# Optimization experiments

Measured on AMD Instinct MI355X. Metric: run time of the kernel, lower is better.

## Reference

```python
"""Hybrid interleaved decoder trunk: 4 layers alternating multi-head latent attention (MLA,
DeepSeek-V3 style, decoupled rotary key) and a Griffin/Hawk recurrent block (RG-LRU), each
followed by a dense squared-ReLU MLP. Every sub-layer uses sandwich RMSNorm (pre + post);
the post-normed output is added to the residual stream.

Inputs:  x (BATCH, SEQ, D_MODEL) float32, positions (BATCH, SEQ) int32, per-layer weights.
Output:  (BATCH, SEQ, D_MODEL).
"""
import math
import jax, jax.numpy as jnp
from jax import lax

D_MODEL = 1024
BATCH = 2
SEQ = 16384
DEPTH = 4

N_MIXERS = 2
N_MLA = (DEPTH + 1) // 2
N_LRU = DEPTH // 2

MLA_HEADS = 8
QK_NOPE_DIM = 128
QK_ROPE_DIM = 64
V_HEAD_DIM = 128
Q_LORA_RANK = 384
KV_LORA_RANK = 256
ROPE_THETA = 10000.0
Q_BLOCK = 128
ATTN_SCALE = 1.0 / math.sqrt(QK_NOPE_DIM + QK_ROPE_DIM)

LRU_WIDTH = D_MODEL
LRU_BLOCKS = 8
LRU_BLOCK_SIZE = LRU_WIDTH // LRU_BLOCKS
CONV_WIDTH = 4
LRU_C = 8.0

FFN_HIDDEN = 4 * D_MODEL
NORM_EPS = 1e-6


def _rmsnorm(x, g):
    x32 = x.astype(jnp.float32)
    y = x32 * lax.rsqrt(jnp.mean(x32 * x32, axis=-1, keepdims=True) + NORM_EPS)
    return (y * g.astype(jnp.float32)).astype(x.dtype)


def _rotary(x, cos, sin):
    half = x.shape[-1] // 2
    x1, x2 = x[..., :half], x[..., half:]
    return jnp.concatenate([x1 * cos - x2 * sin, x2 * cos + x1 * sin], axis=-1)


def _mla(h, positions, w_in, q_norm, kv_norm, w_uq, w_ukv, w_o):
    B, S, _ = h.shape
    H = MLA_HEADS
    proj = h @ w_in
    c_q = _rmsnorm(proj[..., :Q_LORA_RANK], q_norm)
    c_kv = _rmsnorm(proj[..., Q_LORA_RANK:Q_LORA_RANK + KV_LORA_RANK], kv_norm)
    k_rope = proj[..., Q_LORA_RANK + KV_LORA_RANK:]
    q = (c_q @ w_uq).reshape(B, S, H, QK_NOPE_DIM + QK_ROPE_DIM)
    q_nope, q_rope = q[..., :QK_NOPE_DIM], q[..., QK_NOPE_DIM:]
    kv = (c_kv @ w_ukv).reshape(B, S, H, QK_NOPE_DIM + V_HEAD_DIM)
    k_nope, v = kv[..., :QK_NOPE_DIM], kv[..., QK_NOPE_DIM:]

    inv_freq = ROPE_THETA ** (-jnp.arange(0, QK_ROPE_DIM, 2, dtype=jnp.float32) / QK_ROPE_DIM)
    ang = positions.astype(jnp.float32)[..., None] * inv_freq
    cos, sin = jnp.cos(ang).astype(h.dtype), jnp.sin(ang).astype(h.dtype)
    q_rope = _rotary(q_rope, cos[:, :, None, :], sin[:, :, None, :])
    k_rope = _rotary(k_rope, cos, sin)

    nqb = S // Q_BLOCK
    qn_b = q_nope.reshape(B, nqb, Q_BLOCK, H, QK_NOPE_DIM).transpose(1, 0, 2, 3, 4)
    qr_b = q_rope.reshape(B, nqb, Q_BLOCK, H, QK_ROPE_DIM).transpose(1, 0, 2, 3, 4)
    kpos = jnp.arange(S)

    def attend(args):
        qn, qr, blk = args
        s = (jnp.einsum('bqhd,bkhd->bhqk', qn, k_nope)
             + jnp.einsum('bqhr,bkr->bhqk', qr, k_rope)).astype(jnp.float32) * ATTN_SCALE
        qpos = blk * Q_BLOCK + jnp.arange(Q_BLOCK)
        s = jnp.where(kpos[None, :] <= qpos[:, None], s, -jnp.inf)
        p = jax.nn.softmax(s, axis=-1).astype(v.dtype)
        return jnp.einsum('bhqk,bkhd->bqhd', p, v)

    o = lax.map(attend, (qn_b, qr_b, jnp.arange(nqb)))
    o = o.transpose(1, 0, 2, 3, 4).reshape(B, S, H * V_HEAD_DIM)
    return o @ w_o


def _rglru_block(h, w_in, conv_w, conv_b, w_a, b_a, w_x, b_x, lam, w_out):
    B, S, _ = h.shape
    proj = h @ w_in
    gate = jax.nn.gelu(proj[..., :LRU_WIDTH], approximate=True)
    rec = proj[..., LRU_WIDTH:]
    xp = jnp.pad(rec, ((0, 0), (CONV_WIDTH - 1, 0), (0, 0)))
    xc = conv_b + sum(xp[:, k:k + S] * conv_w[k] for k in range(CONV_WIDTH))
    xc32 = xc.astype(jnp.float32)
    xb = xc32.reshape(B, S, LRU_BLOCKS, LRU_BLOCK_SIZE)
    r = jax.nn.sigmoid(jnp.einsum('bsnc,ncd->bsnd', xb, w_a.astype(jnp.float32)).reshape(B, S, LRU_WIDTH)
                       + b_a.astype(jnp.float32))
    i = jax.nn.sigmoid(jnp.einsum('bsnc,ncd->bsnd', xb, w_x.astype(jnp.float32)).reshape(B, S, LRU_WIDTH)
                       + b_x.astype(jnp.float32))
    log_a = -LRU_C * r * jax.nn.softplus(-lam.astype(jnp.float32))
    a = jnp.exp(log_a)
    b = jnp.sqrt(-jnp.expm1(2.0 * log_a)) * (i * xc32)

    def combine(left, right):
        a1, b1 = left
        a2, b2 = right
        return a1 * a2, a2 * b1 + b2

    _, hs = lax.associative_scan(combine, (a, b), axis=1)
    return (gate * hs.astype(h.dtype)) @ w_out


def _sq_relu_mlp(h, w_up, w_down):
    u = jax.nn.relu(h @ w_up)
    return (u * u) @ w_down


def setup_inputs(seed: int = 0) -> dict:
    key = jax.random.key(seed)
    ks = jax.random.split(key, 24)
    f32 = jnp.float32

    def nrm(k, shape, fan_in):
        return jax.random.normal(k, shape, f32) * (fan_in ** -0.5)

    def gain(k, shape):
        return 1.0 + 0.05 * jax.random.normal(k, shape, f32)

    x = jax.random.normal(ks[0], (BATCH, SEQ, D_MODEL), f32)
    positions = jnp.broadcast_to(jnp.arange(SEQ, dtype=jnp.int32), (BATCH, SEQ))
    mla_in = Q_LORA_RANK + KV_LORA_RANK + QK_ROPE_DIM
    u = jax.random.uniform(ks[14], (N_LRU, LRU_WIDTH), f32, 0.9, 0.999)
    s0 = u ** (1.0 / LRU_C)
    lam = jnp.log(s0) - jnp.log1p(-s0)
    return {
        "x": x,
        "positions": positions,
        "mix_pre_norm": gain(ks[1], (DEPTH, D_MODEL)),
        "mix_post_norm": gain(ks[2], (DEPTH, D_MODEL)),
        "ffn_pre_norm": gain(ks[3], (DEPTH, D_MODEL)),
        "ffn_post_norm": gain(ks[4], (DEPTH, D_MODEL)),
        "mla_w_in": nrm(ks[5], (N_MLA, D_MODEL, mla_in), D_MODEL),
        "mla_q_norm": gain(ks[6], (N_MLA, Q_LORA_RANK)),
        "mla_kv_norm": gain(ks[7], (N_MLA, KV_LORA_RANK)),
        "mla_w_uq": nrm(ks[8], (N_MLA, Q_LORA_RANK, MLA_HEADS * (QK_NOPE_DIM + QK_ROPE_DIM)), Q_LORA_RANK),
        "mla_w_ukv": nrm(ks[9], (N_MLA, KV_LORA_RANK, MLA_HEADS * (QK_NOPE_DIM + V_HEAD_DIM)), KV_LORA_RANK),
        "mla_w_o": nrm(ks[10], (N_MLA, MLA_HEADS * V_HEAD_DIM, D_MODEL), MLA_HEADS * V_HEAD_DIM),
        "lru_w_in": nrm(ks[11], (N_LRU, D_MODEL, 2 * LRU_WIDTH), D_MODEL),
        "lru_conv_w": nrm(ks[12], (N_LRU, CONV_WIDTH, LRU_WIDTH), CONV_WIDTH),
        "lru_conv_b": 0.01 * jax.random.normal(ks[13], (N_LRU, LRU_WIDTH), f32),
        "lru_w_a": nrm(ks[15], (N_LRU, LRU_BLOCKS, LRU_BLOCK_SIZE, LRU_BLOCK_SIZE), LRU_BLOCK_SIZE),
        "lru_b_a": 0.01 * jax.random.normal(ks[16], (N_LRU, LRU_WIDTH), f32),
        "lru_w_x": nrm(ks[17], (N_LRU, LRU_BLOCKS, LRU_BLOCK_SIZE, LRU_BLOCK_SIZE), LRU_BLOCK_SIZE),
        "lru_b_x": 0.01 * jax.random.normal(ks[18], (N_LRU, LRU_WIDTH), f32),
        "lru_lambda": lam,
        "lru_w_out": nrm(ks[19], (N_LRU, LRU_WIDTH, D_MODEL), LRU_WIDTH),
        "ffn_w_up": nrm(ks[20], (DEPTH, D_MODEL, FFN_HIDDEN), D_MODEL),
        "ffn_w_down": nrm(ks[21], (DEPTH, FFN_HIDDEN, D_MODEL), FFN_HIDDEN),
    }


def reference(x, positions, mix_pre_norm, mix_post_norm, ffn_pre_norm, ffn_post_norm,
              mla_w_in, mla_q_norm, mla_kv_norm, mla_w_uq, mla_w_ukv, mla_w_o,
              lru_w_in, lru_conv_w, lru_conv_b, lru_w_a, lru_b_a, lru_w_x, lru_b_x,
              lru_lambda, lru_w_out, ffn_w_up, ffn_w_down):
    for layer in range(DEPTH):
        j = layer // N_MIXERS
        hn = _rmsnorm(x, mix_pre_norm[layer])
        if layer % N_MIXERS == 0:
            y = _mla(hn, positions, mla_w_in[j], mla_q_norm[j], mla_kv_norm[j],
                     mla_w_uq[j], mla_w_ukv[j], mla_w_o[j])
        else:
            y = _rglru_block(hn, lru_w_in[j], lru_conv_w[j], lru_conv_b[j], lru_w_a[j], lru_b_a[j],
                             lru_w_x[j], lru_b_x[j], lru_lambda[j], lru_w_out[j])
        x = x + _rmsnorm(y, mix_post_norm[layer])
        hn = _rmsnorm(x, ffn_pre_norm[layer])
        y = _sq_relu_mlp(hn, ffn_w_up[layer], ffn_w_down[layer])
        x = x + _rmsnorm(y, ffn_post_norm[layer])
    return x
```

## Files before the change

### kernel.hip

```cpp
#include <hip/hip_runtime.h>
#include <hip/hip_bf16.h>
#include <hip/hip_cooperative_groups.h>
#include <cstdio>
#include <cstdint>
namespace cg = cooperative_groups;

__device__ __forceinline__ float xor1f(float v)  { return __int_as_float(__builtin_amdgcn_mov_dpp(__float_as_int(v), 0xB1, 0xF, 0xF, false)); }
__device__ __forceinline__ float xor2f(float v)  { return __int_as_float(__builtin_amdgcn_mov_dpp(__float_as_int(v), 0x4E, 0xF, 0xF, false)); }
__device__ __forceinline__ float xor4f(float v)  { return __int_as_float(__builtin_amdgcn_ds_swizzle(__float_as_int(v), 0x101F)); }
__device__ __forceinline__ float xor8f(float v)  { return __int_as_float(__builtin_amdgcn_ds_swizzle(__float_as_int(v), 0x201F)); }
__device__ __forceinline__ float xor16f(float v) { return __int_as_float(__builtin_amdgcn_ds_swizzle(__float_as_int(v), 0x401F)); }
__device__ __forceinline__ float sum32f(float v) { auto rr = __builtin_amdgcn_permlane32_swap(__float_as_uint(v), __float_as_uint(v), false, false); return __uint_as_float(rr[0]) + __uint_as_float(rr[1]); }
__device__ __forceinline__ int lane_id_fresh() { int l; asm volatile("v_mbcnt_lo_u32_b32 %0, -1, 0\n\tv_mbcnt_hi_u32_b32 %0, -1, %0" : "=v"(l)); return l; }
namespace pg8 {
#define PG8_LAS __attribute__((address_space(3)))
typedef unsigned short bf16_t;
typedef short bf16x8 __attribute__((ext_vector_type(8)));
typedef float f32x4 __attribute__((ext_vector_type(4)));
typedef unsigned u32x4 __attribute__((ext_vector_type(4)));
constexpr int BM = 256, BK = 64, HALF = 128, HTB = HALF * BK * 2  , STAGE_BYTES = 8 * HTB, NXCD = 8, WGM = 8;

__host__ __device__ __forceinline__ int lds_byte(int r, int c) { const int st = (r >> 4) * 2 + (c >> 5), rr = r & 15, cc = c & 31, ob = rr * 64 + cc * 2; return st * 1024 + (ob ^ (((ob >> 9) & 1) << 5)); }
__host__ __device__ __forceinline__ void stage_rc(int b, int& R, int& C) { const int st = b / 1024, sb = b % 1024, swz = sb ^ (((sb >> 9) & 1) << 5); R = (st >> 1) * 16 + swz / 64; C = (st & 1) * 32 + (swz % 64) / 2; }
__host__ __device__ __forceinline__ int perm32(int rho) { const int n = rho >> 4, i = rho & 15; return 8 * (i >> 2) + 4 * n + (i & 3); }
// ... 279 lines not shown
constexpr float SCALE = 0.07216878364870322f;
constexpr float THR = 8.f;

#define KSWZ(row, colB) ((row) * 256 + ((colB) ^ (((row) & 7) << 4)))
#define KRSWZ(row, colB) ((row) * 128 + ((colB) ^ (((row) & 7) << 4)))
#define SBAR() __builtin_amdgcn_sched_barrier(0)
__device__ __forceinline__ int v_st(int k, int c) { const int kk = (k & ~0xC) | ((k & 4) << 1) | ((k & 8) >> 1); return ((kk >> 3) * 4 + (c >> 5)) * 512 + ((kk & 7) * 32 + (c & 31)) * 2; }
__device__ __forceinline__ int v_rd_base(int lane) { return ((lane & 3) << 3) | (((lane >> 2) & 3) << 6) | (((lane >> 4) & 1) << 5) | (((lane >> 5) & 1) << 8); }
constexpr int v_rd_off(int d0, int ks, int half) { return d0 * 512 + ks * 4096 + half * 2048; }
__device__ __forceinline__ int crow(int r, int hi) { return (r & 3) + 8 * (r >> 2) + 4 * hi; }
__device__ __forceinline__ unsigned cvtpk(float lo, float hi) { unsigned r; asm volatile("v_cvt_pk_bf16_f32 %0, %1, %2" : "=v"(r) : "v"(lo), "v"(hi)); return r; }
__device__ __forceinline__ bf16x8 load8(const u16* p) { return *reinterpret_cast<const bf16x8*>(p); }
__device__ __forceinline__ void mask_tile(f32x16& p0, f32x16& p1, int dq, unsigned W) {
    const float NEG = -__builtin_inff();
#pragma unroll
    for (int r = 0; r < 16; ++r) {
        const int c = (r & 3) + 8 * (r >> 2);
        if ((unsigned)(dq - c) >= W) p0[r] = NEG;
        if ((unsigned)(dq - c - 32) >= W) p1[r] = NEG;
    }
}
__device__ __forceinline__ void partialSM(f32x16& p0, f32x16& p1, float& m_reg, float& mn, float& alpha) {
    float pmax = p0[0]; for (int r = 1; r < 16; ++r) pmax = fmaxf(pmax, p0[r]); for (int r = 0; r < 16; ++r) pmax = fmaxf(pmax, p1[r]);
    { auto rr = __builtin_amdgcn_permlane32_swap(__float_as_uint(pmax), __float_as_uint(pmax), false, false);
      pmax = fmaxf(__uint_as_float(rr[0]), __uint_as_float(rr[1])); }
    constexpr float C2 = 1.4426950408889634f * SCALE;
    if (__builtin_expect(__all((pmax - m_reg) * SCALE <= THR), 1)) { mn = m_reg; alpha = 1.f; }
    else { mn = fmaxf(m_reg, pmax); alpha = __builtin_amdgcn_exp2f((m_reg - mn) * C2); m_reg = mn; }
    const float mnL = -mn * C2;
    for (int r = 0; r < 16; ++r) p0[r] = fmaf(p0[r], C2, mnL); for (int r = 0; r < 16; ++r) p1[r] = fmaf(p1[r], C2, mnL);
    for (int r = 0; r < 16; ++r) p0[r] = __builtin_amdgcn_exp2f(p0[r]);
}
__device__ __forceinline__ void finishSM(f32x16& p0, f32x16& p1, float alpha, float& l_reg, bf16x8& pa0, bf16x8& pa1, bf16x8& pa2, bf16x8& pa3) {
    for (int r = 0; r < 16; ++r) p1[r] = __builtin_amdgcn_exp2f(p1[r]);
    float ps = 0; for (int r = 0; r < 16; ++r) ps += p0[r]; for (int r = 0; r < 16; ++r) ps += p1[r];
    { auto rr = __builtin_amdgcn_permlane32_swap(__float_as_uint(ps), __float_as_uint(ps), false, false);
      ps = __uint_as_float(rr[0]) + __uint_as_float(rr[1]); }
    l_reg = l_reg * alpha + ps;
#define PK4(P, B_, OUT) do { unsigned a0 = cvtpk(P[B_+0], P[B_+1]), a1 = cvtpk(P[B_+2], P[B_+3]);                          \
        unsigned b0 = cvtpk(P[B_+4], P[B_+5]), b1 = cvtpk(P[B_+6], P[B_+7]);                                             \
        auto r0 = __builtin_amdgcn_permlane32_swap(a0, b0, false, false); auto r1 = __builtin_amdgcn_permlane32_swap(a1, b1, false, false); \
        u32x4 w = {r0[0], r1[0], r0[1], r1[1]}; OUT = *reinterpret_cast<bf16x8*>(&w); } while (0)
    PK4(p0, 0, pa0); PK4(p0, 8, pa1); PK4(p1, 0, pa2); PK4(p1, 8, pa3);
#undef PK4
}
template <int KB>
__device__ __forceinline__ void qkt(f32x16& p0, f32x16& p1, const char* K_lds, const char* KR_lds, const bf16x8* qrl, int r32, int hi, const bf16x8* qr) {
    p0 = f32x16{}; p1 = f32x16{};
    __builtin_amdgcn_s_setprio(1);
    const char* kb[4];
#pragma unroll
    for (int dd = 0; dd < 4; ++dd) kb[dd] = K_lds + KB * SHM_K + KSWZ(r32, (dd * 16 + hi * 8) * 2);
#pragma unroll
    for (int d0 = 0; d0 < 8; ++d0) { const char* a = kb[d0 & 3] + (d0 >> 2) * 128;
        bf16x8 b0 = *reinterpret_cast<const bf16x8*>(a);
        bf16x8 b1 = *reinterpret_cast<const bf16x8*>(a + 32 * 256);
        bf16x8 q; if (d0 < NQREG) q = qr[d0]; else q = qrl[(d0 - NQREG) * 64];
        p0 = __builtin_amdgcn_mfma_f32_32x32x16_bf16(b0, q, p0, 0, 0, 0);
        p1 = __builtin_amdgcn_mfma_f32_32x32x16_bf16(b1, q, p1, 0, 0, 0); }
#pragma unroll
    for (int d = 0; d < 4; ++d) { const char* a = KR_lds + KB * SHM_KR + KRSWZ(r32, (d * 16 + hi * 8) * 2);
        bf16x8 b0 = *reinterpret_cast<const bf16x8*>(a);
        bf16x8 b1 = *reinterpret_cast<const bf16x8*>(a + 32 * 128);
        bf16x8 q = qrl[(NQREG_L + d) * 64];
        p0 = __builtin_amdgcn_mfma_f32_32x32x16_bf16(b0, q, p0, 0, 0, 0);
        p1 = __builtin_amdgcn_mfma_f32_32x32x16_bf16(b1, q, p1, 0, 0, 0); }
    __builtin_amdgcn_s_setprio(0);
}
template <int VB>
__device__ __forceinline__ void pv_tile(f32x16* o, int vb0, bf16x8 pa0, bf16x8 pa1, bf16x8 pa2, bf16x8 pa3) {
#define TRRD(dst, off) asm volatile("ds_read_b64_tr_b16 %0, %1 offset:%2" : "=&v"(dst) : "v"(vb0), "i"(off) : "memory")
#define PV_D0(d0) do { s16x4 l0, l1, l2, l3, h0, h1, h2, h3; constexpr int b_ = OFF_V + VB * SHM_V + v_rd_off(d0, 0, 0); \
        TRRD(l0, b_); TRRD(h0, b_ + 2048); TRRD(l1, b_ + 4096); TRRD(h1, b_ + 6144); TRRD(l2, b_ + 8192); TRRD(h2, b_ + 10240); TRRD(l3, b_ + 12288); TRRD(h3, b_ + 14336); \
        asm volatile("s_waitcnt lgkmcnt(0)" ::: "memory"); SBAR();   \
        o[d0] = __builtin_amdgcn_mfma_f32_32x32x16_bf16(pa0, (bf16x8){l0[0], l0[1], l0[2], l0[3], h0[0], h0[1], h0[2], h0[3]}, o[d0], 0, 0, 0);   \
        o[d0] = __builtin_amdgcn_mfma_f32_32x32x16_bf16(pa1, (bf16x8){l1[0], l1[1], l1[2], l1[3], h1[0], h1[1], h1[2], h1[3]}, o[d0], 0, 0, 0);   \
        o[d0] = __builtin_amdgcn_mfma_f32_32x32x16_bf16(pa2, (bf16x8){l2[0], l2[1], l2[2], l2[3], h2[0], h2[1], h2[2], h2[3]}, o[d0], 0, 0, 0);   \
        o[d0] = __builtin_amdgcn_mfma_f32_32x32x16_bf16(pa3, (bf16x8){l3[0], l3[1], l3[2], l3[3], h3[0], h3[1], h3[2], h3[3]}, o[d0], 0, 0, 0); } while (0)
    __builtin_amdgcn_s_setprio(1); PV_D0(0); PV_D0(1); PV_D0(2); PV_D0(3); __builtin_amdgcn_s_setprio(0);
#undef PV_D0
#undef TRRD
}

struct BlockRef { const u16* Q; const u16* K; const u16* V; const u16* KR; u16* O; int P0; };
struct Seam { bf16x8 st_v0, st_v1; };
#define ROWK(p, k0, rr) ((p) + (size_t)((k0) + (rr)) * LDK + sc)
#define VMW() asm volatile("s_waitcnt vmcnt(0)" ::: "memory")
#define VMWN(n) asm volatile("s_waitcnt vmcnt(%0)" :: "i"(n) : "memory")
#define ATT_LAS __attribute__((address_space(3)))
#define SLOAD_H(Kp, Vp, KRp, k0, bf) do { S.st_v0 = load8(ROWK(Vp, k0, sr)); S.st_v1 = load8(ROWK(Vp, k0, 32 + sr));              \
        __builtin_amdgcn_global_load_lds((const unsigned*)((Kp) + (size_t)((k0) + sr) * LDK + ksc), (ATT_LAS unsigned*)(ldsL + OFF_K + (bf) * SHM_K + wid * 1024), 16, 0, 0); \
        __builtin_amdgcn_global_load_lds((const unsigned*)((Kp) + (size_t)((k0) + 32 + sr) * LDK + ksc), (ATT_LAS unsigned*)(ldsL + OFF_K + (bf) * SHM_K + 8192 + wid * 1024), 16, 0, 0); \
        __builtin_amdgcn_global_load_lds((const unsigned*)((KRp) + (size_t)((k0) + krr) * LDKR + krsc), (ATT_LAS unsigned*)(ldsL + OFF_KR + (bf) * SHM_KR + wid * 1024), 16, 0, 0); } while (0)
#define SWRITE_HK(bf) do { } while (0)
#define SWRITE_HV(bf) do { *(bf16x8*)(V_lds + (bf) * SHM_V + vst0) = S.st_v0; *(bf16x8*)(V_lds + (bf) * SHM_V + vst1) = S.st_v1; } while (0)
#define SWRITE_H(bf) do { SWRITE_HV(bf); SWRITE_HK(bf); } while (0)
__device__ __forceinline__ void attn_prime(const BlockRef& cur, char* lds, Seam& S, int tid0) {
    int tid_ = tid0; asm volatile("" : "+v"(tid_));
    const int tid = tid_, wid = __builtin_amdgcn_readfirstlane(tid >> 6), lane = tid & 63, r32 = lane & 31, hi = lane >> 5;
    const int sr = tid >> 4, sc = (tid & 15) * 8, ksc = ((tid & 15) ^ (sr & 7)) * 8;
    const int krr = tid >> 3, krsc = ((tid & 7) ^ (krr & 7)) * 8; ATT_LAS unsigned char* ldsL = (ATT_LAS unsigned char*)lds;
    SLOAD_H(cur.K, cur.V, cur.KR, 0, 0); VMW();
    __syncthreads();
}
__device__ __forceinline__ void attn_block(const BlockRef& cur, const BlockRef& nxt, char* lds, Seam& S, int tid0) {
    int tid_ = tid0; asm volatile("" : "+v"(tid_));
    const int tid = tid_, wid = __builtin_amdgcn_readfirstlane(tid >> 6), lane = tid & 63, r32 = lane & 31, hi = lane >> 5;
    const unsigned W = 0x40000000u;
    const int NT = (cur.P0 + QB - 1) / KVBLK + 1;
    const int qlo = cur.P0 + wid * QBLK, qm = qlo + r32 - 4 * hi;
    char* V_lds = lds + OFF_V; char* K_lds = lds + OFF_K; char* KR_lds = lds + OFF_KR;
    float* ws = (float*)(lds + OFF_WS) + wid * 64; float* li_l = ws, * al_l = ws + 32;
    bf16x8* qrl = (bf16x8*)(lds + OFF_QR + wid * QR_WAVE) + lane;
    float m_reg = -1e30f, l_reg = 0; f32x16 o[4] = {};
    const int sr = tid >> 4, sc = (tid & 15) * 8, vst0 = v_st(sr, sc), vst1 = v_st(32 + sr, sc), ksc = ((tid & 15) ^ (sr & 7)) * 8;
    const int krr = tid >> 3, krsc = ((tid & 7) ^ (krr & 7)) * 8; ATT_LAS unsigned char* ldsL = (ATT_LAS unsigned char*)lds;
    const int vb0 = (int)(uintptr_t)lds + v_rd_base(lane);
    const u16* Kh = cur.K; const u16* Vh = cur.V; const u16* KRh = cur.KR;
#define RESC(a) do { if (__any((a) < 1.f)) { if (hi == 0) al_l[r32] = (a); asm volatile("s_waitcnt lgkmcnt(0)" ::: "memory");              \
                     for (int d_ = 0; d_ < 4; ++d_) for (int r = 0; r < 16; ++r) o[d_][r] *= al_l[crow(r, hi)]; } } while (0)
#define KBASE(t) ((t) * KVBLK)
#define MASKT(P0_, P1_, t) do { const int kb_ = KBASE(t); if (kb_ + KVBLK - 1 > qlo) mask_tile(P0_, P1_, qm - kb_, W); } while (0)
#define SEAM_K0() do { VMW(); SWRITE_HK(0); SBAR(); } while (0)
    f32x16 pA0, pA1, pB0, pB1; float mnA, mnB, alA, alB; bf16x8 pa0, pa1, pa2, pa3;
    bf16x8 qr[NQREG > 0 ? NQREG : 1];
    { const u16* qp = cur.Q + (size_t)(wid * QBLK + r32) * LDQ + hi * 8;
#pragma unroll
      for (int d = 0; d < NQREG_L + 4; ++d) qrl[d * 64] = load8(qp + (NQREG + d) * 16);
#pragma unroll
      for (int d0 = 0; d0 < NQREG; ++d0) qr[d0] = load8(qp + d0 * 16); }
    SWRITE_HV(0); SBAR();
    if (NT > 1) SLOAD_H(Kh, Vh, KRh, KBASE(1), 1);
    SBAR(); qkt<0>(pA0, pA1, K_lds, KR_lds, qrl, r32, hi, qr);
    MASKT(pA0, pA1, 0); partialSM(pA0, pA1, m_reg, mnA, alA);
    if (NT > 1) { VMW(); SWRITE_H(1); }
    __syncthreads();
#define HALF_STEP(PX0, PX1, mnX, alX, PY0, PY1, alY, t, KB, VB, SB) do {                                                      \
        SBAR(); qkt<KB>(PX0, PX1, K_lds, KR_lds, qrl, r32, hi, qr);                                                          \
        finishSM(PY0, PY1, alY, l_reg, pa0, pa1, pa2, pa3); SBAR();                                                           \
        if ((t) + 1 < NT) { SLOAD_H(Kh, Vh, KRh, KBASE((t) + 1), SB); SBAR(); }                                                   \
        pv_tile<VB>(o, vb0, pa0, pa1, pa2, pa3); MASKT(PX0, PX1, (t)); partialSM(PX0, PX1, m_reg, mnX, alX);                  \
        __syncthreads();                                                                                                      \
        if ((t) + 1 < NT) { VMW(); SWRITE_H(SB); }                                                                            \
        RESC(alX); __syncthreads(); } while (0)
    for (int t = 1; t + 1 < NT; t += 2) {
        HALF_STEP(pB0, pB1, mnB, alB, pA0, pA1, alA, t, 1, 0, 0);
        HALF_STEP(pA0, pA1, mnA, alA, pB0, pB1, alB, t + 1, 0, 1, 1);
    }
    const bool even = (NT & 1) == 0;
    if (even) { SBAR(); qkt<1>(pB0, pB1, K_lds, KR_lds, qrl, r32, hi, qr); SBAR(); }
    SLOAD_H(nxt.K, nxt.V, nxt.KR, 0, 0); SBAR();
    finishSM(pA0, pA1, alA, l_reg, pa0, pa1, pa2, pa3); SBAR();
    pv_tile<0>(o, vb0, pa0, pa1, pa2, pa3);
    if (even) { MASKT(pB0, pB1, NT - 1); partialSM(pB0, pB1, m_reg, mnB, alB); __syncthreads(); RESC(alB);
        finishSM(pB0, pB1, alB, l_reg, pa0, pa1, pa2, pa3); SBAR(); pv_tile<1>(o, vb0, pa0, pa1, pa2, pa3); }
    SBAR(); SEAM_K0();
    if (hi == 0) li_l[r32] = l_reg; asm volatile("s_waitcnt lgkmcnt(0)" ::: "memory");
    float rli[16];
#pragma unroll
    for (int r = 0; r < 16; ++r) rli[r] = __builtin_amdgcn_rcpf(li_l[crow(r, hi)]);
    u16* Ow = cur.O + (size_t)(wid * QBLK) * LDO;
#pragma unroll
    for (int r = 0; r < 16; ++r) { const int orow = crow(r, hi);
#pragma unroll
        for (int d0 = 0; d0 < 4; ++d0) { const float v = o[d0][r] * rli[r];
            const float vn = xor1f(v);
            if ((r32 & 1) == 0) *(unsigned*)(Ow + (size_t)orow * LDO + d0 * 32 + r32) = cvtpk(v, vn); } }
    __syncthreads();
#undef RESC
#undef KBASE
#undef MASKT
#undef SEAM_K0
#undef HALF_STEP
}
struct Tensors { const u16* q; const u16* kv; const u16* kr; u16* o; };
__device__ __forceinline__ BlockRef make_ref(const Tensors& T, int L, int pass) {
    const int bh = (L & 7) + 8 * (L >> 8), x = (L >> 3) & 31, b = bh >> 3, h = bh & 7, qb = pass ? 63 - x : x;
    BlockRef r; const size_t row0 = (size_t)b * SEQ;
    r.Q = T.q + (row0 + (size_t)qb * QB) * LDQ + h * 192; r.K = T.kv + row0 * LDK + h * 256; r.V = r.K + 128; r.KR = T.kr + row0 * LDKR;
    r.O = T.o + (row0 + (size_t)qb * QB) * LDO + h * 128; r.P0 = qb * QB;
    return r;
}
__device__ __forceinline__ void attn_phase(char* lds, const Tensors& T, int tid0) {
    const int total = 512, stride = gridDim.x;
    int L = blockIdx.x; if (L >= total) return;
    int pass = 0;
    BlockRef cur = make_ref(T, L, 0);
    Seam S;
    attn_prime(cur, lds, S, tid0);
    for (;;) {
        const bool more_pass = pass == 0, more_item = L + stride < total, last = !more_pass && !more_item;
        int passn = pass + 1, Ln = L;
        if (!more_pass) { passn = 0; Ln = more_item ? L + stride : L; }
        const BlockRef nxt = last ? cur : make_ref(T, Ln, passn);
        attn_block(cur, nxt, lds, S, tid0);
        if (last) break;
        cur = nxt; pass = passn; L = Ln;
    }
}
#undef ROWK
#undef VMW
#undef VMWN
#undef SLOAD_H
#undef SWRITE_HK
#undef SWRITE_HV
#undef SWRITE_H
#undef SBAR
}
namespace xb {
#define LAS __attribute__((address_space(3)))
#define XB_TMO      128
#define XB_XCNT(j)  (256  + 64 * (j))
#define XB_XSUB(j)  (1280 + 64 * (j))
#define XB_XGEN(j)  (2304 + 64 * (j))
#define XB_TOP      3328
#define XB_TOPGEN   3392
#define XCD_BAR_WORDS 3456
#define XB_SPIN_CAP (1u << 18)

__device__ __forceinline__ unsigned xb_ld(unsigned* p)              { return __hip_atomic_load(p, __ATOMIC_RELAXED, __HIP_MEMORY_SCOPE_AGENT); }
__device__ __forceinline__ unsigned xb_add(unsigned* p, unsigned v) { return __hip_atomic_fetch_add(p, v, __ATOMIC_RELAXED, __HIP_MEMORY_SCOPE_AGENT); }
__device__ __forceinline__ unsigned xb_xcc_id() { return (unsigned)__builtin_amdgcn_s_getreg((3 << 11) | 20) & 0xFu; }
#define XB_SPIN(cond, bar) do { unsigned _sp = 0; while (cond) { __builtin_amdgcn_s_sleep(1); \
    if ((++_sp & 255u) == 0u) { if (xb_ld(&(bar)[XB_TMO])) break; if (_sp > XB_SPIN_CAP) { atomicAdd(&(bar)[XB_TMO], 1u); break; } } } } while (0)

struct XcdBarrier {
    unsigned* bar; unsigned x;
    volatile LAS unsigned* st;
};

__device__ __forceinline__ XcdBarrier xcd_barrier_post(unsigned* bar, volatile LAS unsigned* st) {
    XcdBarrier b; b.bar = bar; b.x = xb_xcc_id(); b.st = st;
    if (threadIdx.x == 0) (void)xb_add(&bar[XB_XCNT(b.x)], 1u);
    return b;
}
__device__ __forceinline__ void xcd_barrier_complete(unsigned* bar, unsigned x, unsigned& nloc, unsigned& nx) {
    const unsigned G = gridDim.x * gridDim.y * gridDim.z;
    unsigned sum, cnt, mine, sp = 0u;
    for (;;) {
        sum = 0u; cnt = 0u; mine = 0u;
#pragma unroll
        for (unsigned j = 0; j < 16; ++j) { const unsigned c = xb_ld(&bar[XB_XCNT(j)]); sum += c; cnt += (c > 0u) ? 1u : 0u; mine = (j == x) ? c : mine; }
        if (sum == G) break;
        __builtin_amdgcn_s_sleep(1);
        if ((++sp & 255u) == 0u) { if (xb_ld(&bar[XB_TMO])) break; if (sp > XB_SPIN_CAP) { atomicAdd(&bar[XB_TMO], 1u); break; } }
    }
    nloc = mine > 0u ? mine : 1u; nx = cnt > 0u ? cnt : 1u;
}

__device__ __forceinline__ void xcd_barrier(const XcdBarrier& b, bool t0  ) {
    asm volatile("s_waitcnt vmcnt(0)" ::: "memory");
    __syncthreads();
    if (t0) {
        unsigned* bar = b.bar;
        __builtin_amdgcn_s_waitcnt(0);
        unsigned nloc = b.st[0], nx = b.st[1];
        if (nloc == 0u) { xcd_barrier_complete(bar, b.x, nloc, nx); b.st[0] = nloc; b.st[1] = nx; }
        const unsigned old = xb_add(&bar[XB_XSUB(b.x)], 1u);
        const unsigned gen = old / nloc;
        if (old + 1u == (gen + 1u) * nloc) {
            __builtin_amdgcn_fence(__ATOMIC_RELEASE, "agent");
            asm volatile("s_waitcnt vmcnt(0)" ::: "memory");
            const unsigned og = xb_add(&bar[XB_TOP], 1u);
            const unsigned tg = og / nx;
            if (og + 1u == (tg + 1u) * nx) xb_add(&bar[XB_TOPGEN], 1u);
            else XB_SPIN(xb_ld(&bar[XB_TOPGEN]) == tg, bar);
            __builtin_amdgcn_fence(__ATOMIC_ACQUIRE, "agent");
            xb_add(&bar[XB_XGEN(b.x)], 1u);
            asm volatile("s_waitcnt vmcnt(0)" ::: "memory");
        } else {
            XB_SPIN(xb_ld(&bar[XB_XGEN(b.x)]) == gen, bar);
            __builtin_amdgcn_fence(__ATOMIC_ACQUIRE, "agent");
            asm volatile("s_waitcnt vmcnt(0)" ::: "memory");
        }
    }
    __syncthreads();
}
#undef LAS
}
#ifndef PROBE_ATT_REPS
#define PROBE_ATT_REPS 1
#endif
#ifndef PROBE_SYNC_REPS
#define PROBE_SYNC_REPS 1
#endif
#ifndef PROBE_THIN_REPS
#define PROBE_THIN_REPS 1
#endif
#ifndef PROBE_PRO_REPS
#define PROBE_PRO_REPS 1
#endif
#ifndef PROBE_GEMM_REPS
#define PROBE_GEMM_REPS 1
#endif
namespace mk {
typedef unsigned short u16;
typedef float f32x4 __attribute__((ext_vector_type(4)));
constexpr int M = 32768, D = 1024, SEQ = 16384;
constexpr float EPS = 1e-6f;
constexpr size_t MB = (size_t)1 << 20;
__host__ __device__ constexpr size_t WT_MLA(int j) { return (size_t)j * 6 * MB; }
__host__ __device__ constexpr size_t WT_LRU(int j) { return 12 * MB + (size_t)j * 8 * MB; }
__host__ __device__ constexpr size_t WT_FFN(int l) { return 28 * MB + (size_t)l * 16 * MB; }
constexpr size_t OFF_UQ = 3 * MB / 2, OFF_UKV = 11 * MB / 4, OFF_WO = 15 * MB / 4, OFF_GT = 4 * MB, OFF_LOUT = 5 * MB, OFF_DOWN = 8 * MB;
constexpr size_t WS_COS = 96 * MB, WS_SIN = 100 * MB, WS_SA = 104 * MB, WS_SB = 105 * MB;
constexpr size_t WS_HN = 112 * MB, WS_Y = 176 * MB, WS_U = 240 * MB, WS_END = 496 * MB;
constexpr size_t U_PROJ = 64 * MB, U_CQ = 112 * MB, U_CKV = 136 * MB, U_KR = 152 * MB, U_Q = 160 * MB, U_O = 64 * MB;
constexpr size_t U_GATE = 0, U_XC = 64 * MB, U_REC = 128 * MB, U_LA = 128 * MB, U_B = 192 * MB;
constexpr size_t WS_RS = 108 * MB;
constexpr int SCAN_L = 128, SCAN_NC = SEQ / SCAN_L;

__device__ __forceinline__ unsigned f2bf(float f) { unsigned u = __float_as_uint(f); return (u + 0x7fffu + ((u >> 16) & 1u)) >> 16; }
__device__ __forceinline__ unsigned pk2(float lo, float hi) { return f2bf(lo) | (f2bf(hi) << 16); }
__device__ __forceinline__ float bflo(unsigned w) { return __uint_as_float(w << 16); }
__device__ __forceinline__ float bfhi(unsigned w) { return __uint_as_float(w & 0xffff0000u); }
__device__ __forceinline__ float bf1(u16 h) { return __uint_as_float(((unsigned)h) << 16); }
__device__ __forceinline__ float wave_sum(float v) {
    v += xor1f(v); v += xor2f(v); v += xor4f(v); v += xor8f(v); v += xor16f(v);
    return sum32f(v);
}
__device__ __forceinline__ void transpose_item(const float* W, int ldw, u16* WT, int ldt, int nblk, float* scr, int item, int lane) {
    const int kb = item / nblk, nb = item % nblk, k0 = 64 * kb, n0 = 32 * nb;
#pragma unroll 8
    for (int i = 0; i < 32; ++i) { const int kk = 2 * i + (lane >> 5); scr[kk * 33 + (lane & 31)] = W[(size_t)(k0 + kk) * ldw + n0 + (lane & 31)]; }
    asm volatile("s_waitcnt lgkmcnt(0)" ::: "memory");
    const int c = lane & 7;
#pragma unroll
    for (int j = 0; j < 4; ++j) { const int n = (lane >> 3) + 8 * j; const float* s = scr + (8 * c) * 33 + n;
        uint4 o; o.x = pk2(s[0 * 33], s[1 * 33]); o.y = pk2(s[2 * 33], s[3 * 33]); o.z = pk2(s[4 * 33], s[5 * 33]); o.w = pk2(s[6 * 33], s[7 * 33]);
        *(uint4*)(WT + (size_t)(n0 + n) * ldt + k0 + 8 * c) = o; }
    asm volatile("s_waitcnt lgkmcnt(0)" ::: "memory");
}
struct Params { const float* in[23]; float* out; unsigned char* ws; };
enum { I_X = 0, I_POS, I_MIXPRE, I_MIXPOST, I_FFNPRE, I_FFNPOST, I_MLA_WIN, I_MLA_QN, I_MLA_KVN, I_MLA_WUQ, I_MLA_WUKV, I_MLA_WO,
       I_LRU_WIN, I_LRU_CW, I_LRU_CB, I_LRU_WA, I_LRU_BA, I_LRU_WX, I_LRU_BX, I_LRU_LAM, I_LRU_WOUT, I_FFN_UP, I_FFN_DOWN };

__device__ __forceinline__ void prologue_weights(const __attribute__((address_space(4))) Params& p, float* scr, int gw, int NGW, int lane) {
    u16* wt = (u16*)p.ws;
    constexpr int IT_MLA = 352 + 288 + 256 + 512, IT_LRU = 1024 + 128 + 512, IT_FFN = 4096, TOTAL = 2 * IT_MLA + 2 * IT_LRU + 4 * IT_FFN;
    for (int it = gw; it < TOTAL; it += NGW) {
        int r = it; const float* W; int ldw, ldt, nblk; u16* WT;
        if (r < 2 * IT_MLA) { const int j = r / IT_MLA; r -= j * IT_MLA; u16* base = wt + WT_MLA(j) / 2;
            if (r < 352) { W = p.in[I_MLA_WIN] + (size_t)j * 1024 * 704; ldw = 704; nblk = 22; WT = base; ldt = 1024; }
            else if (r < 640) { r -= 352; W = p.in[I_MLA_WUQ] + (size_t)j * 384 * 1536; ldw = 1536; nblk = 48; WT = base + OFF_UQ / 2; ldt = 384; }
            else if (r < 896) { r -= 640; W = p.in[I_MLA_WUKV] + (size_t)j * 256 * 2048; ldw = 2048; nblk = 64; WT = base + OFF_UKV / 2; ldt = 256; }
            else { r -= 896; W = p.in[I_MLA_WO] + (size_t)j * 1024 * 1024; ldw = 1024; nblk = 32; WT = base + OFF_WO / 2; ldt = 1024; }
        } else if (r < 2 * IT_MLA + 2 * IT_LRU) { r -= 2 * IT_MLA; const int j = r / IT_LRU; r -= j * IT_LRU; u16* base = wt + WT_LRU(j) / 2;
            if (r < 1024) { W = p.in[I_LRU_WIN] + (size_t)j * 1024 * 2048; ldw = 2048; nblk = 64; WT = base; ldt = 1024; }
            else if (r < 1152) { r -= 1024; const int which = r >> 3, gt = which >> 3, n = which & 7; r &= 7;
                W = p.in[gt ? I_LRU_WX : I_LRU_WA] + (size_t)j * 8 * 128 * 128 + (size_t)n * 128 * 128; ldw = 128; nblk = 4;
                WT = base + OFF_GT / 2 + (size_t)(n * 256 + gt * 128) * 256 + 128 * (n & 1); ldt = 256; }
            else { r -= 1152; W = p.in[I_LRU_WOUT] + (size_t)j * 1024 * 1024; ldw = 1024; nblk = 32; WT = base + OFF_LOUT / 2; ldt = 1024; }
        } else { r -= 2 * IT_MLA + 2 * IT_LRU; const int l = r / IT_FFN; r -= l * IT_FFN; u16* base = wt + WT_FFN(l) / 2;
            if (r < 2048) { W = p.in[I_FFN_UP] + (size_t)l * 1024 * 4096; ldw = 4096; nblk = 128; WT = base; ldt = 1024; }
            else { r -= 2048; W = p.in[I_FFN_DOWN] + (size_t)l * 4096 * 1024; ldw = 1024; nblk = 32; WT = base + OFF_DOWN / 2; ldt = 4096; }
        }
        transpose_item(W, ldw, WT, ldt, nblk, scr, r, lane);
    }
}
__device__ __forceinline__ void rowop(const u16* y, const float* xin, float* xout, u16* hn, float* rs, const float* gpost, const float* gpre, int gw, int NGW, int lane) {
    f32x4 gp[4], gq[4];
#pragma unroll
    for (int j = 0; j < 4; ++j) { gp[j] = gpost ? *(const f32x4*)(gpost + j * 256 + lane * 4) : (f32x4){0.f, 0.f, 0.f, 0.f}; gq[j] = gpre ? *(const f32x4*)(gpre + j * 256 + lane * 4) : (f32x4){0.f, 0.f, 0.f, 0.f}; }
    for (int row = gw; row < M; row += NGW) {
        f32x4 xv[4];
#pragma unroll
        for (int j = 0; j < 4; ++j) xv[j] = *(const f32x4*)(xin + (size_t)row * D + j * 256 + lane * 4);
        if (y) {
            f32x4 yv[4]; float ss = 0.f;
#pragma unroll
            for (int j = 0; j < 4; ++j) { const uint2 w = *(const uint2*)(y + (size_t)row * D + j * 256 + lane * 4);
                yv[j] = (f32x4){bflo(w.x), bfhi(w.x), bflo(w.y), bfhi(w.y)}; ss += (yv[j].x * yv[j].x + yv[j].y * yv[j].y) + (yv[j].z * yv[j].z + yv[j].w * yv[j].w); }
            const float r = rsqrtf(wave_sum(ss) * (1.f / D) + EPS);
#pragma unroll
            for (int j = 0; j < 4; ++j) xv[j] = xv[j] + (yv[j] * r) * gp[j];
        }
        if (xout) {
#pragma unroll
        for (int j = 0; j < 4; ++j) *(f32x4*)(xout + (size_t)row * D + j * 256 + lane * 4) = xv[j]; }
        if (gpre) {
            float s2 = 0.f;
#pragma unroll
            for (int j = 0; j < 4; ++j) s2 += (xv[j].x * xv[j].x + xv[j].y * xv[j].y) + (xv[j].z * xv[j].z + xv[j].w * xv[j].w);
            const float ms2 = wave_sum(s2) * (1.f / D) + EPS; const float r2 = rsqrtf(ms2);
            if (rs && lane == 0) rs[row] = ms2 * r2;
#pragma unroll
            for (int j = 0; j < 4; ++j) { const f32x4 h = (xv[j] * r2) * gq[j]; uint2 w; w.x = pk2(h.x, h.y); w.y = pk2(h.z, h.w);
                *(uint2*)(hn + (size_t)row * D + j * 256 + lane * 4) = w; }
        }
    }
}
__device__ __forceinline__ void qkvnorm(const u16* proj, u16* cq, u16* ckv, u16* kr, const float* qn, const float* kvn, const float* ctab, const float* stab, int gw, int NGW, int lane) {
    float gq[6], gk[4];
#pragma unroll
    for (int j = 0; j < 6; ++j) gq[j] = qn[lane + 64 * j];
#pragma unroll
    for (int j = 0; j < 4; ++j) gk[j] = kvn[lane + 64 * j];
    for (int row = gw; row < M; row += NGW) {
        const u16* pr = proj + (size_t)row * 768;
        float a[6], b[4], s1 = 0.f, s2 = 0.f;
#pragma unroll
        for (int j = 0; j < 6; ++j) { a[j] = bf1(pr[lane + 64 * j]); s1 += a[j] * a[j]; }
#pragma unroll
        for (int j = 0; j < 4; ++j) { b[j] = bf1(pr[384 + lane + 64 * j]); s2 += b[j] * b[j]; }
        const float x1 = bf1(pr[640 + (lane & 31)]), x2 = bf1(pr[672 + (lane & 31)]);
        const float r1 = rsqrtf(wave_sum(s1) * (1.f / 384.f) + EPS), r2 = rsqrtf(wave_sum(s2) * (1.f / 256.f) + EPS);
#pragma unroll
// ... 45 lines not shown
        SA[((size_t)b * SCAN_NC + c) * D + ch] = P; SB[((size_t)b * SCAN_NC + c) * D + ch] = h;
    }
}
__device__ __forceinline__ void scanC(const u16* A, const u16* B, const float* SA, const float* SB, const u16* gate, u16* hg, int tid) {
    for (int item = blockIdx.x; item < 2 * SCAN_NC * 2; item += gridDim.x) {
        const int half = item & 1, c = (item >> 1) % SCAN_NC, b = item / (2 * SCAN_NC), ch = half * 512 + tid;
        const size_t base = ((size_t)b * SEQ + (size_t)c * SCAN_L) * D + ch;
        float h = 0.f;
        for (int cc = 0; cc < c; ++cc) { const size_t so = ((size_t)b * SCAN_NC + cc) * D + ch; h = SA[so] * h + SB[so]; }
        for (int t0 = 0; t0 < SCAN_L; t0 += 16) {
            u16 aw[16], bw[16], gv[16];
#pragma unroll
            for (int u = 0; u < 16; ++u) { aw[u] = A[base + (size_t)(t0 + u) * D]; bw[u] = B[base + (size_t)(t0 + u) * D]; gv[u] = gate[base + (size_t)(t0 + u) * D]; }
#pragma unroll
            for (int u = 0; u < 16; ++u) { h = __expf(bf1(aw[u])) * h + bf1(bw[u]); hg[base + (size_t)(t0 + u) * D] = (u16)f2bf(bf1(gv[u]) * h); }
        }
    }
}

constexpr int LDS_MAIN = att::LDS_BYTES > pg8::STAGE_BYTES ? att::LDS_BYTES : pg8::STAGE_BYTES, LDS_BYTES = LDS_MAIN + 16;
constexpr size_t WS_BAR = 106 * MB;
constexpr size_t WS_CNT1 = WS_BAR + 16384, WS_CNT2 = WS_BAR + 49152, CTL_BYTES = 81920, WS_XS1 = 107 * MB, WS_XS2 = 107 * MB + MB / 2;
constexpr int XL_OFF = 131072;
static_assert(XL_OFF + 8192 <= LDS_MAIN && XCD_BAR_WORDS * 4 <= 16384 && att::LDS_BYTES <= LDS_MAIN && pg8::STAGE_BYTES <= LDS_MAIN && LDS_BYTES <= 160 * 1024, "LDS map");

__global__ void __launch_bounds__(512, 2) fwd_mega(Params p_arg) {
    extern __shared__ __attribute__((aligned(16))) unsigned char lds[];
    cg::grid_group grid = cg::this_grid();
    (void)p_arg;
    volatile __attribute__((address_space(3))) unsigned* bst = (volatile __attribute__((address_space(3))) unsigned*)((__attribute__((address_space(3))) unsigned char*)lds + LDS_MAIN);
    if (threadIdx.x < 4) bst[threadIdx.x] = 0u;
    __syncthreads();
    const int wave_s = __builtin_amdgcn_readfirstlane(threadIdx.x >> 6);
    const unsigned bar_x = xb::xb_xcc_id();
    (void)xb::xcd_barrier_post((unsigned*)(p_arg.ws + WS_BAR), bst);
#define GRID_BAR() do { unsigned bx_ = bar_x; asm volatile("" : "+s"(bx_)); xb::XcdBarrier bb_; bb_.bar = (unsigned*)(ws + WS_BAR); bb_.x = bx_; bb_.st = bst; xb::xcd_barrier(bb_, tid == 0); } while (0)
    typedef const __attribute__((address_space(4))) Params* KParams;
    KParams pp = (KParams)__builtin_amdgcn_kernarg_segment_ptr();
#define FRESH() int tid_ = wave_s * 64 + lane_id_fresh(); asm volatile("" : "+v"(tid_)); asm volatile("" : "+s"(pp)); const __attribute__((address_space(4))) Params& p = *pp; \
    const int tid = tid_, lane = tid & 63, wave = __builtin_amdgcn_readfirstlane(tid >> 6); \
    const int G = gridDim.x, gw = blockIdx.x * 8 + wave, NGW = G * 8, gtid = blockIdx.x * 512 + tid, NGT = G * 512; \
    unsigned char* ws = p.ws; float* x = p.out; u16* hn = (u16*)(ws + WS_HN); u16* ybuf = (u16*)(ws + WS_Y); unsigned char* U = ws + WS_U; \
    float* ctab = (float*)(ws + WS_COS); float* stab = (float*)(ws + WS_SIN); float* SA = (float*)(ws + WS_SA); float* SB = (float*)(ws + WS_SB); \
    (void)lane; (void)wave; (void)gw; (void)NGW; (void)gtid; (void)NGT; (void)x; (void)hn; (void)ybuf; (void)U; (void)ctab; (void)stab; (void)SA; (void)SB;
    {
    FRESH();

    for (int prep = 0; prep < PROBE_PRO_REPS; ++prep) {
    prologue_weights(p, (float*)lds + wave * (64 * 33), gw, NGW, lane);
    for (int i = gtid; i < 2 * 2048 * 16; i += NGT) { const int j = i >> 15, row = (i >> 4) & 2047, chn = i & 15, n = row >> 8;
        *(uint4*)((u16*)(ws + WT_LRU(j) + OFF_GT) + (size_t)row * 256 + 128 * ((n & 1) ^ 1) + chn * 8) = make_uint4(0u, 0u, 0u, 0u); }
    { const int* pos = (const int*)p.in[I_POS];
      for (int i = gtid; i < M * 32; i += NGT) { const int row = i >> 5, f = i & 31;
        const float inv = __builtin_amdgcn_exp2f(-(float)f * (13.287712379549449f / 32.f));
        const float ang = (float)pos[row] * inv;
        double rev = (double)ang * 0.15915494309189535; rev -= __builtin_rint(rev);
        ctab[i] = __builtin_amdgcn_cosf((float)rev); stab[i] = __builtin_amdgcn_sinf((float)rev); } }
    rowop(nullptr, p.in[I_X], nullptr, hn, (float*)(ws + WS_RS), nullptr, p.in[I_MIXPRE], gw, NGW, lane);
    }
    if (ws == nullptr) grid.sync();
    GRID_BAR();
    }

#pragma nounroll
    for (int layer = 0; layer < 4; ++layer) {
#pragma nounroll
        for (int op = 0; op < 10; ++op) {
            FRESH();
            const int j = layer >> 1; const bool lru = (layer & 1) != 0;
            const u16* wtm = (const u16*)(ws + WT_MLA(j)); const u16* wtl = (const u16*)(ws + WT_LRU(j)); const u16* wtf = (const u16*)(ws + WT_FFN(layer));
            int gk = 0;
            pg8::Gemm g{}; pg8::EpiB E{};
            if (op == 6 || op == 9) continue;
            const float* gprev = p.in[op == 5 ? I_MIXPRE : I_FFNPRE] + layer * D;
            const float* gpost = p.in[op == 5 ? I_MIXPOST : I_FFNPOST] + layer * D;
            const float* gpre = op == 5 ? p.in[I_FFNPRE] + layer * D : (layer < 3 ? p.in[I_MIXPRE] + (layer + 1) * D : nullptr);
            if (op == 7) { gk = 1; g = pg8::Gemm{hn, wtf, M, 4096, 1024, 1024, 1024, 0}; E = pg8::EpiB{(u16*)U, 4096, 0, 0, 1}; }
            else if (op == 8) { gk = 3; g = pg8::Gemm{(const u16*)U, wtf + OFF_DOWN / 2, M, 1024, 4096, 4096, 4096, 0}; }
            else if (!lru) {
                u16* proj = (u16*)(U + U_PROJ); u16* cq = (u16*)(U + U_CQ); u16* ckv = (u16*)(U + U_CKV); u16* kr = (u16*)(U + U_KR); u16* q = (u16*)(U + U_Q); u16* o = (u16*)(U + U_O); u16* kv = ybuf;
                if (op == 0) { gk = 1; g = pg8::Gemm{hn, wtm, M, 768, 1024, 1024, 1024, 0}; E = pg8::EpiB{proj, 768, 0, 0, 0}; }
                else if (op == 1) for (int rep = 0; rep < PROBE_THIN_REPS; ++rep) qkvnorm(proj, cq, ckv, kr, p.in[I_MLA_QN] + j * 384, p.in[I_MLA_KVN] + j * 256, ctab, stab, gw, NGW, lane);
                else if (op == 2) { gk = 1; g = pg8::Gemm{cq, wtm + OFF_UQ / 2, M, 1536, 384, 384, 384, 0}; E = pg8::EpiB{q, 1536, 0, 0, 0}; }
                else if (op == 3) { qrope(q, ctab, stab, gw, NGW, lane); gk = 1; g = pg8::Gemm{ckv, wtm + OFF_UKV / 2, M, 2048, 256, 256, 256, 0}; E = pg8::EpiB{kv, 2048, 0, 0, 0}; }
                else if (op == 4) { const att::Tensors T{q, kv, kr, o}; for (int rep = 0; rep < PROBE_ATT_REPS; ++rep) att::attn_phase((char*)lds, T, tid); }
                else { gk = 3; g = pg8::Gemm{o, wtm + OFF_WO / 2, M, 1024, 1024, 1024, 1024, 0}; }
            } else {
                u16* gate = (u16*)(U + U_GATE); u16* xc = (u16*)(U + U_XC); u16* rec = (u16*)(U + U_REC); u16* Bb = (u16*)(U + U_B); u16* Ab = (u16*)(U + U_LA); u16* hg = xc;
                if (op == 0) { gk = 1; g = pg8::Gemm{hn, wtl, M, 2048, 1024, 1024, 1024, 0}; E = pg8::EpiB{gate, 1024, 1024, (size_t)(U_REC - U_GATE) / 2, 2}; }
                else if (op == 1) for (int rep = 0; rep < PROBE_THIN_REPS; ++rep) conv_phase(rec, xc, p.in[I_LRU_CW] + j * 4 * D, p.in[I_LRU_CB] + j * D, gtid, NGT);
                else if (op == 2) { gk = 2; g = pg8::Gemm{xc, wtl + OFF_GT / 2, M, 2048, 256, 1024, 256, 512}; }
                else if (op == 3) for (int rep = 0; rep < PROBE_THIN_REPS; ++rep) scanA(Ab, Bb, SA, SB, tid);
                else if (op == 4) for (int rep = 0; rep < PROBE_THIN_REPS; ++rep) scanC(Ab, Bb, SA, SB, gate, hg, tid);
                else { gk = 3; g = pg8::Gemm{hg, wtl + OFF_LOUT / 2, M, 1024, 1024, 1024, 1024, 0}; }
            }
            for (int rep = 0; rep < PROBE_GEMM_REPS; ++rep)
            if (gk == 1) { pg8::StaticOrder S; S.init(g.M, g.N, G, (int)blockIdx.x);
                pg8::gemm_phase<pg8::EpiB, pg8::StaticOrder, true>((PG8_LAS unsigned char*)lds, g, S, E, tid); }
            else if (gk == 2) { pg8::StaticOrder S; S.init(g.M, g.N, G, (int)blockIdx.x);
                const pg8::EpiGate EG{(const u16*)(U + U_XC), (u16*)(U + U_LA), (u16*)(U + U_B), p.in[I_LRU_BA] + j * D, p.in[I_LRU_BX] + j * D, p.in[I_LRU_LAM] + j * D};
                pg8::gemm_phase<pg8::EpiGate, pg8::StaticOrder, true>((PG8_LAS unsigned char*)lds, g, S, EG, tid); }
            else if (gk == 3) { pg8::StaticOrder S; S.init(g.M, g.N, G, (int)blockIdx.x);
                const unsigned target = 32u * (unsigned)(layer * 2 + (op == 8 ? 2 : 1));
                const pg8::RowStats st1{(float*)(ws + WS_XS1), (unsigned*)(ws + WS_CNT1), target}, st2{(float*)(ws + WS_XS2), (unsigned*)(ws + WS_CNT2), target};
                const pg8::EpiNormRes EN{hn, (float*)(ws + WS_RS), x, gprev, gpost, gpre, st1, st2, (PG8_LAS unsigned char*)lds + XL_OFF};
                pg8::gemm_phase<pg8::EpiNormRes, pg8::StaticOrder, true>((PG8_LAS unsigned char*)lds, g, S, EN, tid); }
            if (!(layer == 3 && op == 8)) { for (int rep = 0; rep < PROBE_SYNC_REPS; ++rep) GRID_BAR(); }
        }
    }
}
}

extern "C" void kernel_launch(void* const* d_in, const int* in_sizes, int n_in, void* d_out, int out_size, void* d_ws, size_t ws_size, hipStream_t stream) {
    static int grid = 0;
    if (grid == 0) {
        if (n_in != 23 || in_sizes[0] != mk::M * mk::D || out_size != mk::M * mk::D || ws_size < mk::WS_END) {
            fprintf(stderr, "kernel_launch: unexpected shapes (n_in %d, in0 %d, out %d, ws %zu); nothing launched\n", n_in, n_in > 0 ? in_sizes[0] : -1, out_size, ws_size); grid = -1; return; }
        int dev = 0, cus = 0, per_cu = 0;
        (void)hipGetDevice(&dev); (void)hipDeviceGetAttribute(&cus, hipDeviceAttributeMultiprocessorCount, dev);
        if (hipFuncSetAttribute((const void*)mk::fwd_mega, hipFuncAttributeMaxDynamicSharedMemorySize, mk::LDS_BYTES) != hipSuccess) { fprintf(stderr, "kernel_launch: hipFuncSetAttribute failed\n"); grid = -1; return; }
        if (hipOccupancyMaxActiveBlocksPerMultiprocessor(&per_cu, (const void*)mk::fwd_mega, 512, mk::LDS_BYTES) != hipSuccess || per_cu < 1) { fprintf(stderr, "kernel_launch: occupancy query says %d blocks per CU\n", per_cu); per_cu = 1; }
        (void)hipGetLastError();
        grid = cus > 0 ? cus : 256;
    }
    if (grid < 0) return;
    mk::Params p{};
    for (int i = 0; i < 23; ++i) p.in[i] = (const float*)d_in[i];
    p.out = (float*)d_out; p.ws = (unsigned char*)d_ws;
    if (hipMemsetAsync((char*)d_ws + mk::WS_BAR, 0, mk::CTL_BYTES, stream) != hipSuccess) { fprintf(stderr, "kernel_launch: hipMemsetAsync failed\n"); return; }
    void* args[] = {&p};
    hipError_t e = hipLaunchCooperativeKernel((const void*)mk::fwd_mega, dim3(grid), dim3(512), args, mk::LDS_BYTES, stream);
    if (e != hipSuccess) fprintf(stderr, "kernel_launch: cooperative launch failed: %s (grid %d)\n", hipGetErrorString(e), grid);
}
```

Before: 7.560 ms.

## Fuse query rotary into attention Q load and drop a grid barrier

The separate qrope pass over the query tensor is removed. Rotary embedding of the query rope slice now happens inside the attention block while loading Q into LDS, using precomputed cos/sin tables. Because qrope no longer runs in op 3, the grid barrier after op 2 of MLA layers is skipped, and the weight transpose now uses vectorized float4 loads. The risks are extra register pressure and extra table loads inside the attention prologue, and rotary being recomputed once per KV-pass block.

```diff
diff --git a/kernel.hip b/kernel.hip
--- a/kernel.hip
+++ b/kernel.hip
@@ -385,7 +385,7 @@
 #undef TRRD
 }
 
-struct BlockRef { const u16* Q; const u16* K; const u16* V; const u16* KR; u16* O; int P0; };
+struct BlockRef { const u16* Q; const u16* K; const u16* V; const u16* KR; u16* O; int P0; int row0; };
 struct Seam { bf16x8 st_v0, st_v1; };
 #define ROWK(p, k0, rr) ((p) + (size_t)((k0) + (rr)) * LDK + sc)
 #define VMW() asm volatile("s_waitcnt vmcnt(0)" ::: "memory")
@@ -406,7 +406,7 @@
     SLOAD_H(cur.K, cur.V, cur.KR, 0, 0); VMW();
     __syncthreads();
 }
-__device__ __forceinline__ void attn_block(const BlockRef& cur, const BlockRef& nxt, char* lds, Seam& S, int tid0) {
+__device__ __forceinline__ void attn_block(const BlockRef& cur, const BlockRef& nxt, char* lds, Seam& S, int tid0, const float* ctab, const float* stab) {
     int tid_ = tid0; asm volatile("" : "+v"(tid_));
     const int tid = tid_, wid = __builtin_amdgcn_readfirstlane(tid >> 6), lane = tid & 63, r32 = lane & 31, hi = lane >> 5;
     const unsigned W = 0x40000000u;
@@ -429,7 +429,18 @@
     bf16x8 qr[NQREG > 0 ? NQREG : 1];
     { const u16* qp = cur.Q + (size_t)(wid * QBLK + r32) * LDQ + hi * 8;
 #pragma unroll
-      for (int d = 0; d < NQREG_L + 4; ++d) qrl[d * 64] = load8(qp + (NQREG + d) * 16);
+      for (int d = 0; d < NQREG_L; ++d) qrl[d * 64] = load8(qp + (NQREG + d) * 16);
+      const size_t trow = (size_t)(cur.row0 + wid * QBLK + r32) * 32 + hi * 8;
+#pragma unroll
+      for (int pr = 0; pr < 2; ++pr) {
+          const bf16x8 x1 = load8(qp + 128 + pr * 16), x2 = load8(qp + 128 + 32 + pr * 16);
+          const f32x4 c0 = *(const f32x4*)(ctab + trow + pr * 16), c1 = *(const f32x4*)(ctab + trow + pr * 16 + 4), s0 = *(const f32x4*)(stab + trow + pr * 16), s1 = *(const f32x4*)(stab + trow + pr * 16 + 4);
+          float o1[8], o2[8];
+#pragma unroll
+          for (int e = 0; e < 8; ++e) { const float a = __uint_as_float(((unsigned)(unsigned short)x1[e]) << 16), b = __uint_as_float(((unsigned)(unsigned short)x2[e]) << 16);
+              const float cc = e < 4 ? c0[e & 3] : c1[e & 3], ss = e < 4 ? s0[e & 3] : s1[e & 3]; o1[e] = a * cc - b * ss; o2[e] = b * cc + a * ss; }
+          u32x4 w1 = {cvtpk(o1[0], o1[1]), cvtpk(o1[2], o1[3]), cvtpk(o1[4], o1[5]), cvtpk(o1[6], o1[7])}, w2 = {cvtpk(o2[0], o2[1]), cvtpk(o2[2], o2[3]), cvtpk(o2[4], o2[5]), cvtpk(o2[6], o2[7])};
+          qrl[(NQREG_L + pr) * 64] = *reinterpret_cast<bf16x8*>(&w1); qrl[(NQREG_L + 2 + pr) * 64] = *reinterpret_cast<bf16x8*>(&w2); }
 #pragma unroll
       for (int d0 = 0; d0 < NQREG; ++d0) qr[d0] = load8(qp + d0 * 16); }
     SWRITE_HV(0); SBAR();
@@ -476,12 +487,12 @@
 #undef SEAM_K0
 #undef HALF_STEP
 }
-struct Tensors { const u16* q; const u16* kv; const u16* kr; u16* o; };
+struct Tensors { const u16* q; const u16* kv; const u16* kr; u16* o; const float* ctab; const float* stab; };
 __device__ __forceinline__ BlockRef make_ref(const Tensors& T, int L, int pass) {
     const int bh = (L & 7) + 8 * (L >> 8), x = (L >> 3) & 31, b = bh >> 3, h = bh & 7, qb = pass ? 63 - x : x;
     BlockRef r; const size_t row0 = (size_t)b * SEQ;
     r.Q = T.q + (row0 + (size_t)qb * QB) * LDQ + h * 192; r.K = T.kv + row0 * LDK + h * 256; r.V = r.K + 128; r.KR = T.kr + row0 * LDKR;
-    r.O = T.o + (row0 + (size_t)qb * QB) * LDO + h * 128; r.P0 = qb * QB;
+    r.O = T.o + (row0 + (size_t)qb * QB) * LDO + h * 128; r.P0 = qb * QB; r.row0 = b * SEQ + qb * QB;
     return r;
 }
 __device__ __forceinline__ void attn_phase(char* lds, const Tensors& T, int tid0) {
@@ -496,7 +507,7 @@
         int passn = pass + 1, Ln = L;
         if (!more_pass) { passn = 0; Ln = more_item ? L + stride : L; }
         const BlockRef nxt = last ? cur : make_ref(T, Ln, passn);
-        attn_block(cur, nxt, lds, S, tid0);
+        attn_block(cur, nxt, lds, S, tid0, T.ctab, T.stab);
         if (last) break;
         cur = nxt; pass = passn; L = Ln;
     }
@@ -624,8 +635,9 @@
 }
 __device__ __forceinline__ void transpose_item(const float* W, int ldw, u16* WT, int ldt, int nblk, float* scr, int item, int lane) {
     const int kb = item / nblk, nb = item % nblk, k0 = 64 * kb, n0 = 32 * nb;
-#pragma unroll 8
-    for (int i = 0; i < 32; ++i) { const int kk = 2 * i + (lane >> 5); scr[kk * 33 + (lane & 31)] = W[(size_t)(k0 + kk) * ldw + n0 + (lane & 31)]; }
+#pragma unroll
+    for (int i = 0; i < 8; ++i) { const int kk = 8 * i + (lane >> 3); const f32x4 v = *(const f32x4*)(W + (size_t)(k0 + kk) * ldw + n0 + (lane & 7) * 4);
+        float* s = scr + kk * 33 + (lane & 7) * 4; s[0] = v.x; s[1] = v.y; s[2] = v.z; s[3] = v.w; }
     asm volatile("s_waitcnt lgkmcnt(0)" ::: "memory");
     const int c = lane & 7;
 #pragma unroll
@@ -837,8 +849,8 @@
                 if (op == 0) { gk = 1; g = pg8::Gemm{hn, wtm, M, 768, 1024, 1024, 1024, 0}; E = pg8::EpiB{proj, 768, 0, 0, 0}; }
                 else if (op == 1) for (int rep = 0; rep < PROBE_THIN_REPS; ++rep) qkvnorm(proj, cq, ckv, kr, p.in[I_MLA_QN] + j * 384, p.in[I_MLA_KVN] + j * 256, ctab, stab, gw, NGW, lane);
                 else if (op == 2) { gk = 1; g = pg8::Gemm{cq, wtm + OFF_UQ / 2, M, 1536, 384, 384, 384, 0}; E = pg8::EpiB{q, 1536, 0, 0, 0}; }
-                else if (op == 3) { qrope(q, ctab, stab, gw, NGW, lane); gk = 1; g = pg8::Gemm{ckv, wtm + OFF_UKV / 2, M, 2048, 256, 256, 256, 0}; E = pg8::EpiB{kv, 2048, 0, 0, 0}; }
-                else if (op == 4) { const att::Tensors T{q, kv, kr, o}; for (int rep = 0; rep < PROBE_ATT_REPS; ++rep) att::attn_phase((char*)lds, T, tid); }
+                else if (op == 3) { gk = 1; g = pg8::Gemm{ckv, wtm + OFF_UKV / 2, M, 2048, 256, 256, 256, 0}; E = pg8::EpiB{kv, 2048, 0, 0, 0}; }
+                else if (op == 4) { const att::Tensors T{q, kv, kr, o, ctab, stab}; for (int rep = 0; rep < PROBE_ATT_REPS; ++rep) att::attn_phase((char*)lds, T, tid); }
                 else { gk = 3; g = pg8::Gemm{o, wtm + OFF_WO / 2, M, 1024, 1024, 1024, 1024, 0}; }
             } else {
                 u16* gate = (u16*)(U + U_GATE); u16* xc = (u16*)(U + U_XC); u16* rec = (u16*)(U + U_REC); u16* Bb = (u16*)(U + U_B); u16* Ab = (u16*)(U + U_LA); u16* hg = xc;
@@ -860,7 +872,7 @@
                 const pg8::RowStats st1{(float*)(ws + WS_XS1), (unsigned*)(ws + WS_CNT1), target}, st2{(float*)(ws + WS_XS2), (unsigned*)(ws + WS_CNT2), target};
                 const pg8::EpiNormRes EN{hn, (float*)(ws + WS_RS), x, gprev, gpost, gpre, st1, st2, (PG8_LAS unsigned char*)lds + XL_OFF};
                 pg8::gemm_phase<pg8::EpiNormRes, pg8::StaticOrder, true>((PG8_LAS unsigned char*)lds, g, S, EN, tid); }
-            if (!(layer == 3 && op == 8)) { for (int rep = 0; rep < PROBE_SYNC_REPS; ++rep) GRID_BAR(); }
+            if (!(layer == 3 && op == 8) && !(!lru && op == 2)) { for (int rep = 0; rep < PROBE_SYNC_REPS; ++rep) GRID_BAR(); }
         }
     }
 }
```

New measurement: 7.546 ms. Within noise of the previous version (-0.2%).
